# Kernel optimization log

Hardware: AMD Instinct MI355X
Metric: run time of the kernel (lower is better)

The kernel has to match this reference:

```python
import math
import jax, jax.numpy as jnp
from jax import lax
import numpy as np

D_MODEL = 1024
BATCH = 4
SEQ = 4096
DEPTH = 4

CHUNK = 64
S5_WIDTH = 512
S5_GROUP = 16
S5_GROUPS = S5_WIDTH // S5_GROUP
S5_STATE = 64
DT_MIN = 1e-3
DT_MAX = 1e-1
MLA_HEADS = 8
QK_NOPE = 64
QK_ROPE = 32
V_HEAD = 64
Q_LORA = 384
KV_LORA = 256
ROPE_THETA = 10000.0
Q_BLOCK = 128
SGU_WIDTH = 512
SGU_GROUPS = 4
SGU_CHUNK = 128
N_BRANCH = 3
BRANCH_WIDTH = 512
FF_HIDDEN = -(-8 * D_MODEL // (3 * 256)) * 256
DEEPNORM_ALPHA = (2 * DEPTH) ** 0.25
DEEPNORM_BETA = (8 * DEPTH) ** -0.25
LN_EPS = 1e-5
RMS_EPS = 1e-6
NEG_INF = -1e30
IN_WIDTHS = (S5_WIDTH, Q_LORA, KV_LORA, QK_ROPE, SGU_WIDTH, SGU_WIDTH, N_BRANCH * D_MODEL)
IN_OFFSETS = tuple(int(o) for o in np.cumsum(IN_WIDTHS)[:-1])
IN_WIDTH = sum(IN_WIDTHS)


def layer_norm(x, g, b):
    xf = x.astype(jnp.float32)
    mu = jnp.mean(xf, axis=-1, keepdims=True)
    var = jnp.mean(jnp.square(xf - mu), axis=-1, keepdims=True)
    return ((xf - mu) * lax.rsqrt(var + LN_EPS)).astype(x.dtype) * g + b


def rms_norm(x, g):
    xf = x.astype(jnp.float32)
    return (xf * lax.rsqrt(jnp.mean(xf * xf, axis=-1, keepdims=True) + RMS_EPS)).astype(x.dtype) * g


def rope(x, cos, sin):
    x1, x2 = jnp.split(x, 2, axis=-1)
    return jnp.concatenate([x1 * cos - x2 * sin, x2 * cos + x1 * sin], axis=-1)


def _complex_affine_combine(left, right):
    ar1, ai1, br1, bi1 = left
    ar2, ai2, br2, bi2 = right
    return (ar2 * ar1 - ai2 * ai1,
            ar2 * ai1 + ai2 * ar1,
            ar2 * br1 - ai2 * bi1 + br2,
            ar2 * bi1 + ai2 * br1 + bi2)


def s5_mixer(u, lam_re, lam_im, log_dt, b_re, b_im, c_re, c_im, d, w_glu, b_glu):
    f32 = jnp.float32
    bsz, seq, _ = u.shape
    uf = u.astype(f32)
    ug = uf.reshape(bsz, seq, S5_GROUPS, S5_GROUP)
    dt = jnp.exp(log_dt.astype(f32))[:, None]
    lr = lam_re.astype(f32)
    li = lam_im.astype(f32)
    mag = jnp.exp(lr * dt)
    a_re = mag * jnp.cos(li * dt)
    a_im = mag * jnp.sin(li * dt)
    den = lr * lr + li * li
    f_re = ((a_re - 1.0) * lr + a_im * li) / den
    f_im = (a_im * lr - (a_re - 1.0) * li) / den
    br = b_re.astype(f32)
    bi = b_im.astype(f32)
    bb_re = f_re[..., None] * br - f_im[..., None] * bi
    bb_im = f_re[..., None] * bi + f_im[..., None] * br
    bu_re = jnp.einsum('bsgc,gpc->bsgp', ug, bb_re)
    bu_im = jnp.einsum('bsgc,gpc->bsgp', ug, bb_im)
    a_re_t = jnp.broadcast_to(a_re, (1, seq) + a_re.shape)
    a_im_t = jnp.broadcast_to(a_im, (1, seq) + a_im.shape)
    _, _, h_re, h_im = lax.associative_scan(
        _complex_affine_combine, (a_re_t, a_im_t, bu_re, bu_im), axis=1)
    y = (jnp.einsum('bsgp,gcp->bsgc', h_re, c_re.astype(f32))
         - jnp.einsum('bsgp,gcp->bsgc', h_im, c_im.astype(f32)))
    y = y.reshape(bsz, seq, S5_WIDTH) + d.astype(f32) * uf
    z = jax.nn.gelu(y)
    out = z * jax.nn.sigmoid(z @ w_glu.astype(f32) + b_glu.astype(f32))
    return out.astype(u.dtype)


def mla_mixer(cq, ckv, k_pe, q_norm, w_q_up, kv_norm, w_kv_up, cos, sin):
    bsz, seq, _ = cq.shape
    q = (rms_norm(cq, q_norm) @ w_q_up).reshape(bsz, seq, MLA_HEADS, QK_NOPE + QK_ROPE)
    q_nope = q[..., :QK_NOPE]
    q_pe = rope(q[..., QK_NOPE:], cos[:, None, :], sin[:, None, :])
    kv = (rms_norm(ckv, kv_norm) @ w_kv_up).reshape(bsz, seq, MLA_HEADS, QK_NOPE + V_HEAD)
    k_nope = kv[..., :QK_NOPE]
    v = kv[..., QK_NOPE:]
    k_pe = rope(k_pe, cos, sin)
    n_blk = seq // Q_BLOCK
    scale = (QK_NOPE + QK_ROPE) ** -0.5
    q_nope_b = q_nope.reshape(bsz, n_blk, Q_BLOCK, MLA_HEADS, QK_NOPE).transpose(1, 0, 2, 3, 4)
    q_pe_b = q_pe.reshape(bsz, n_blk, Q_BLOCK, MLA_HEADS, QK_ROPE).transpose(1, 0, 2, 3, 4)
    key_chunk = jnp.arange(seq) // CHUNK

    def attend_block(args):
        blk, qn, qp = args
        s = (jnp.einsum('bqhd,bkhd->bhqk', qn, k_nope)
             + jnp.einsum('bqhr,bkr->bhqk', qp, k_pe))
        s = s.astype(jnp.float32) * scale
        q_chunk = (blk * Q_BLOCK + jnp.arange(Q_BLOCK)) // CHUNK
        mask = key_chunk[None, :] <= q_chunk[:, None]
        s = jnp.where(mask, s, NEG_INF)
        p = jax.nn.softmax(s, axis=-1).astype(v.dtype)
        return jnp.einsum('bhqk,bkhd->bqhd', p, v)

    o = lax.map(attend_block, (jnp.arange(n_blk), q_nope_b, q_pe_b))
    return o.transpose(1, 0, 2, 3, 4).reshape(bsz, seq, MLA_HEADS * V_HEAD)


def sgu_mixer(u, v, ln_g, ln_b, w_s, b_s):
    bsz, seq, _ = u.shape
    u = jax.nn.gelu(u)
    v = layer_norm(jax.nn.gelu(v), ln_g, ln_b)
    n_chunk = seq // SGU_CHUNK
    vg = v.reshape(bsz, n_chunk, SGU_CHUNK, SGU_GROUPS, SGU_WIDTH // SGU_GROUPS)
    pos_chunk = jnp.arange(SGU_CHUNK) // CHUNK
    mask = pos_chunk[None, :] <= pos_chunk[:, None]
    w = jnp.where(mask[None], w_s, 0.0)
    mixed = jnp.einsum('gij,bnjgc->bnigc', w, vg) + b_s.T[:, :, None]
    return u * mixed.reshape(bsz, seq, SGU_WIDTH)


def hybrid_mixer(h, w_in, b_in, lam_re, lam_im, log_dt, b_re, b_im, c_re, c_im, d, w_glu, b_glu,
                 q_norm, w_q_up, kv_norm, w_kv_up, sgu_g, sgu_b, w_s, b_s, w_branch, w_out, cos, sin):
    bsz, seq, _ = h.shape
    proj = h @ w_in + b_in
    u_s5, cq, ckv, k_pe, u_sgu, v_sgu, gate_logits = jnp.split(proj, IN_OFFSETS, axis=-1)
    y_s5 = s5_mixer(u_s5, lam_re, lam_im, log_dt, b_re, b_im, c_re, c_im, d, w_glu, b_glu)
    y_mla = mla_mixer(cq, ckv, k_pe, q_norm, w_q_up, kv_norm, w_kv_up, cos, sin)
    y_sgu = sgu_mixer(u_sgu, v_sgu, sgu_g, sgu_b, w_s, b_s)
    gates = jax.nn.sigmoid(gate_logits).reshape(bsz, seq, N_BRANCH, D_MODEL)
    merged = (gates[:, :, 0] * (y_s5 @ w_branch[0])
              + gates[:, :, 1] * (y_mla @ w_branch[1])
              + gates[:, :, 2] * (y_sgu @ w_branch[2]))
    return merged @ w_out


def swiglu(h, w_in, w_out):
    a, b = jnp.split(h @ w_in, 2, axis=-1)
    return (jax.nn.silu(a) * b) @ w_out


def setup_inputs(seed: int = 0) -> dict:
    key = jax.random.key(seed)
    ks = jax.random.split(key, 32)
    L = DEPTH

    def nrm(k, shape, std):
        return jax.random.normal(k, shape, jnp.float32) * std

    def gain(k, shape):
        return 1.0 + nrm(k, shape, 0.01)

    lam_im0 = jnp.broadcast_to(math.pi * jnp.arange(S5_STATE, dtype=jnp.float32), (L, S5_GROUPS, S5_STATE))
    return {
        'x': nrm(ks[0], (BATCH, SEQ, D_MODEL), 1.0),
        'c': nrm(ks[1], (BATCH, D_MODEL), 1.0),
        'w_ada': nrm(ks[2], (L, D_MODEL, 6 * D_MODEL), 0.02),
        'b_ada': nrm(ks[3], (L, 6 * D_MODEL), 0.01),
        'w_in': nrm(ks[4], (L, D_MODEL, IN_WIDTH), D_MODEL ** -0.5),
        'b_in': nrm(ks[5], (L, IN_WIDTH), 0.01),
        's5_lambda_re': -0.5 + nrm(ks[6], (L, S5_GROUPS, S5_STATE), 0.01),
        's5_lambda_im': lam_im0 + nrm(ks[7], (L, S5_GROUPS, S5_STATE), 0.01),
        's5_log_dt': jax.random.uniform(ks[8], (L, S5_GROUPS), jnp.float32, math.log(DT_MIN), math.log(DT_MAX)),
        's5_b_re': nrm(ks[9], (L, S5_GROUPS, S5_STATE, S5_GROUP), (2 * S5_GROUP) ** -0.5),
        's5_b_im': nrm(ks[10], (L, S5_GROUPS, S5_STATE, S5_GROUP), (2 * S5_GROUP) ** -0.5),
        's5_c_re': nrm(ks[11], (L, S5_GROUPS, S5_GROUP, S5_STATE), S5_STATE ** -0.5),
        's5_c_im': nrm(ks[12], (L, S5_GROUPS, S5_GROUP, S5_STATE), S5_STATE ** -0.5),
        's5_d': nrm(ks[13], (L, S5_WIDTH), 1.0),
        's5_w_glu': nrm(ks[14], (L, S5_WIDTH, S5_WIDTH), S5_WIDTH ** -0.5),
        's5_b_glu': nrm(ks[15], (L, S5_WIDTH), 0.01),
        'mla_q_norm': gain(ks[16], (L, Q_LORA)),
        'mla_w_q_up': nrm(ks[17], (L, Q_LORA, MLA_HEADS * (QK_NOPE + QK_ROPE)), Q_LORA ** -0.5),
        'mla_kv_norm': gain(ks[18], (L, KV_LORA)),
        'mla_w_kv_up': nrm(ks[19], (L, KV_LORA, MLA_HEADS * (QK_NOPE + V_HEAD)), KV_LORA ** -0.5),
        'sgu_ln_g': gain(ks[20], (L, SGU_WIDTH)),
        'sgu_ln_b': nrm(ks[21], (L, SGU_WIDTH), 0.01),
        'sgu_w_s': nrm(ks[22], (L, SGU_GROUPS, SGU_CHUNK, SGU_CHUNK), SGU_CHUNK ** -0.5),
        'sgu_b_s': gain(ks[23], (L, SGU_GROUPS, SGU_CHUNK)),
        'w_branch': nrm(ks[24], (L, N_BRANCH, BRANCH_WIDTH, D_MODEL), BRANCH_WIDTH ** -0.5),
        'w_out': nrm(ks[25], (L, D_MODEL, D_MODEL), DEEPNORM_BETA * D_MODEL ** -0.5),
        'ln1_g': gain(ks[26], (L, D_MODEL)),
        'ln1_b': nrm(ks[27], (L, D_MODEL), 0.01),
        'ffn_w_in': nrm(ks[28], (L, D_MODEL, 2 * FF_HIDDEN), D_MODEL ** -0.5),
        'ffn_w_out': nrm(ks[29], (L, FF_HIDDEN, D_MODEL), DEEPNORM_BETA * FF_HIDDEN ** -0.5),
        'ln2_g': gain(ks[30], (L, D_MODEL)),
        'ln2_b': nrm(ks[31], (L, D_MODEL), 0.01),
    }


def reference(x, c, w_ada, b_ada, w_in, b_in, s5_lambda_re, s5_lambda_im, s5_log_dt, s5_b_re, s5_b_im,
              s5_c_re, s5_c_im, s5_d, s5_w_glu, s5_b_glu, mla_q_norm, mla_w_q_up, mla_kv_norm, mla_w_kv_up,
              sgu_ln_g, sgu_ln_b, sgu_w_s, sgu_b_s, w_branch, w_out, ln1_g, ln1_b, ffn_w_in, ffn_w_out,
              ln2_g, ln2_b):
    seq = x.shape[1]
    inv_freq = 1.0 / (ROPE_THETA ** (jnp.arange(0, QK_ROPE, 2, dtype=jnp.float32) / QK_ROPE))
    ang = jnp.arange(seq, dtype=jnp.float32)[:, None] * inv_freq[None, :]
    cos = jnp.cos(ang).astype(x.dtype)
    sin = jnp.sin(ang).astype(x.dtype)
    c_act = jax.nn.silu(c)
    for l in range(DEPTH):
        ada = (c_act @ w_ada[l] + b_ada[l])[:, None, :]
        sh1, sc1, g1, sh2, sc2, g2 = jnp.split(ada, 6, axis=-1)
        h = x * (1.0 + sc1) + sh1
        y = hybrid_mixer(h, w_in[l], b_in[l], s5_lambda_re[l], s5_lambda_im[l], s5_log_dt[l],
                         s5_b_re[l], s5_b_im[l], s5_c_re[l], s5_c_im[l], s5_d[l], s5_w_glu[l], s5_b_glu[l],
                         mla_q_norm[l], mla_w_q_up[l], mla_kv_norm[l], mla_w_kv_up[l],
                         sgu_ln_g[l], sgu_ln_b[l], sgu_w_s[l], sgu_b_s[l], w_branch[l], w_out[l], cos, sin)
        x = layer_norm(DEEPNORM_ALPHA * x + (1.0 + g1) * y, ln1_g[l], ln1_b[l])
        h = x * (1.0 + sc2) + sh2
        f = swiglu(h, ffn_w_in[l], ffn_w_out[l])
        x = layer_norm(DEEPNORM_ALPHA * x + (1.0 + g2) * f, ln2_g[l], ln2_b[l])
    return x
```

## Files before the change

kernel.hip:

```cpp
#include <hip/hip_runtime.h>
#include <hip/hip_cooperative_groups.h>
#include <cstdint>
#include <cstdio>
namespace cg = cooperative_groups;

#define LAS __attribute__((address_space(3)))
typedef unsigned short bf16_t;
typedef short bf16x8 __attribute__((ext_vector_type(8)));
typedef float f32x4 __attribute__((ext_vector_type(4)));
typedef float f32x16 __attribute__((ext_vector_type(16)));
typedef unsigned u32x4 __attribute__((ext_vector_type(4)));
typedef unsigned u32x2 __attribute__((ext_vector_type(2)));

constexpr int SEQ = 4096, MTOK = 16384, DM = 1024, DEPTH = 4;
constexpr int INW = 5280, INP = 5376;
constexpr int O_US5 = 0, O_CQ = 512, O_CKV = 896, O_KPE = 1152, O_USGU = 1184, O_VSGU = 1696, O_GATE = 2208;
constexpr int FF = 2816, FF2 = 5632, QW = 768;
constexpr float ALPHA = 1.681792830507429f;
constexpr float QSCALE = 0.14724444602590306f;
constexpr int LDS_PHASE = 135168;
constexpr int LDS_BYTES = LDS_PHASE + 16;

constexpr size_t al256(size_t x) { return (x + 255) & ~(size_t)255; }
constexpr size_t WS_W_IN = 0;
// ... 147 lines not shown
#pragma unroll
                for (int m = 0; m < 4; ++m)
#pragma unroll
                    for (int n = 0; n < 2; ++n) acc[a][b][m][n] = (f32x4){0.f, 0.f, 0.f, 0.f};
        cur = nxt; cA = nA; cB = nB; ++ui;
        if (wr == 1) PG8_BAR;
    }
    PG8_WAIT_V(0);
    PG8_BAR;
#undef PG8_SA
#undef PG8_SB
#undef PG8_STAGE
#undef PG8_LDA
#undef PG8_LDB
#undef PG8_MMA
#undef PG8_WAIT_V
#undef PG8_WAIT_L
#undef PG8_BAR
#undef PG8_SCHED
}
}
using pg8::Unit;
typedef f32x4 AccT[2][2][4][2];

__device__ __forceinline__ u32x4 pack8(const f32x4 a, const f32x4 b) { u32x4 w; w.x = cvt_pk_bf16(a[0], a[1]); w.y = cvt_pk_bf16(a[2], a[3]); w.z = cvt_pk_bf16(b[0], b[1]); w.w = cvt_pk_bf16(b[2], b[3]); return w; }
__device__ __forceinline__ void unpack8(const u32x4 w, f32x4& a, f32x4& b) { a = (f32x4){bflo(w.x), bfhi(w.x), bflo(w.y), bfhi(w.y)}; b = (f32x4){bflo(w.z), bfhi(w.z), bflo(w.w), bfhi(w.w)}; }

struct EpiProj { static constexpr bool PERM = true;
    bf16_t* O; const float* bias;
    __device__ __forceinline__ void operator()(const AccT& acc, const Unit& u, int wr, int wc, int fr, int fq) const {
        const int row0 = u.pm * 256 + wr * 64 + fr, col0 = u.pn * 256 + wc * 32 + 8 * fq;
#pragma unroll
        for (int bj = 0; bj < 2; ++bj) { const f32x4 b0 = *(const f32x4*)(bias + col0 + bj * 128), b1 = *(const f32x4*)(bias + col0 + bj * 128 + 4);
#pragma unroll
            for (int ai = 0; ai < 2; ++ai)
#pragma unroll
                for (int m = 0; m < 4; ++m) { bf16_t* p = O + (size_t)(row0 + ai * 128 + m * 16) * INP + col0 + bj * 128;
                    *(u32x4*)p = pack8(acc[ai][bj][m][0] + b0, acc[ai][bj][m][1] + b1); } }
    }
};
struct EpiQ { static constexpr bool PERM = true;
    bf16_t* Q; const float* rstd;
    __device__ __forceinline__ void operator()(const AccT& acc, const Unit& u, int wr, int wc, int fr, int fq) const {
        const int row0 = u.pm * 256 + wr * 64 + fr, col0 = u.pn * 256 + wc * 32 + 8 * fq;
#pragma unroll
        for (int ai = 0; ai < 2; ++ai)
#pragma unroll
            for (int m = 0; m < 4; ++m) { const int row = row0 + ai * 128 + m * 16; const float sc = rstd[row] * QSCALE;
#pragma unroll
                for (int bj = 0; bj < 2; ++bj) *(u32x4*)(Q + (size_t)row * QW + col0 + bj * 128) = pack8(acc[ai][bj][m][0] * sc, acc[ai][bj][m][1] * sc); }
    }
};
struct EpiKV { static constexpr bool PERM = true;
    bf16_t* Kf; bf16_t* Vn; const float* rstd;
    __device__ __forceinline__ void operator()(const AccT& acc, const Unit& u, int wr, int wc, int fr, int fq) const {
        const int row0 = u.pm * 256 + wr * 64 + fr;
#pragma unroll
        for (int ai = 0; ai < 2; ++ai)
#pragma unroll
            for (int m = 0; m < 4; ++m) { const int row = row0 + ai * 128 + m * 16; const float sc = rstd[row];
#pragma unroll
                for (int bj = 0; bj < 2; ++bj) { const int n0 = u.pn * 256 + bj * 128 + wc * 32 + 8 * fq; const u32x4 w = pack8(acc[ai][bj][m][0] * sc, acc[ai][bj][m][1] * sc);
                    if (u.pn < 2) *(u32x4*)(Kf + (size_t)row * QW + (n0 >> 6) * 96 + (n0 & 63)) = w;
                    else *(u32x4*)(Vn + (size_t)row * 512 + (n0 - 512)) = w; } }
    }
};
struct EpiGlu { static constexpr bool PERM = true;
    const bf16_t* Z; bf16_t* O; const float* bias;
    __device__ __forceinline__ void operator()(const AccT& acc, const Unit& u, int wr, int wc, int fr, int fq) const {
        const int row0 = u.pm * 256 + wr * 64 + fr, col0 = u.pn * 256 + wc * 32 + 8 * fq;
#pragma unroll
        for (int bj = 0; bj < 2; ++bj) { const int col = col0 + bj * 128; const f32x4 b0 = *(const f32x4*)(bias + col), b1 = *(const f32x4*)(bias + col + 4);
#pragma unroll
            for (int ai = 0; ai < 2; ++ai)
#pragma unroll
                for (int m = 0; m < 4; ++m) { const int row = row0 + ai * 128 + m * 16; f32x4 z0, z1; unpack8(*(const u32x4*)(Z + (size_t)row * 512 + col), z0, z1);
                    f32x4 a0 = acc[ai][bj][m][0] + b0, a1 = acc[ai][bj][m][1] + b1;
#pragma unroll
                    for (int j = 0; j < 4; ++j) { a0[j] = z0[j] * sigmoidf_(a0[j]); a1[j] = z1[j] * sigmoidf_(a1[j]); }
                    *(u32x4*)(O + (size_t)row * INP + O_US5 + col) = pack8(a0, a1); asm volatile("" ::: "memory"); } }
    }
};
template <int MODE> struct EpiBranch { static constexpr bool PERM = true;
    const bf16_t* gate; float* macc; bf16_t* merged;
    __device__ __forceinline__ void operator()(const AccT& acc, const Unit& u, int wr, int wc, int fr, int fq) const {
        const int row0 = u.pm * 256 + wr * 64 + fr, col0 = u.pn * 256 + wc * 32 + 8 * fq;
#pragma unroll
        for (int ai = 0; ai < 2; ++ai)
#pragma unroll
            for (int m = 0; m < 4; ++m) { const int row = row0 + ai * 128 + m * 16;
#pragma unroll
                for (int bj = 0; bj < 2; ++bj) { const int col = col0 + bj * 128; f32x4 g0, g1; unpack8(*(const u32x4*)(gate + (size_t)row * INP + col), g0, g1);
                    f32x4 a0 = acc[ai][bj][m][0], a1 = acc[ai][bj][m][1];
#pragma unroll
                    for (int j = 0; j < 4; ++j) { a0[j] *= sigmoidf_(g0[j]); a1[j] *= sigmoidf_(g1[j]); }
                    float* mp = macc + (size_t)row * DM + col;
                    if (MODE >= 1) { a0 += *(const f32x4*)mp; a1 += *(const f32x4*)(mp + 4); }
                    if (MODE <= 1) { *(f32x4*)mp = a0; *(f32x4*)(mp + 4) = a1; }
                    else *(u32x4*)(merged + (size_t)row * DM + col) = pack8(a0, a1); asm volatile("" ::: "memory"); } }
    }
};
struct EpiRes { static constexpr bool PERM = false;
    const float* xres; float* pre; const float* gate;
    __device__ __forceinline__ void operator()(const AccT& acc, const Unit& u, int wr, int wc, int fr, int fq) const {
        const int row0 = u.pm * 256 + wr * 64 + fr, col0 = u.pn * 256 + wc * 32 + 4 * fq; const int b = (u.pm * 256) >> 12;
#pragma unroll
        for (int bj = 0; bj < 2; ++bj)
#pragma unroll
            for (int n = 0; n < 2; ++n) { const int col = col0 + bj * 128 + n * 16; const f32x4 gv = *(const f32x4*)(gate + b * 6144 + col) + 1.0f;
#pragma unroll
                for (int ai = 0; ai < 2; ++ai)
#pragma unroll
                    for (int m = 0; m < 4; ++m) { const size_t off = (size_t)(row0 + ai * 128 + m * 16) * DM + col;
                        const f32x4 xv = *(const f32x4*)(xres + off); *(f32x4*)(pre + off) = xv * ALPHA + gv * acc[ai][bj][m][n]; if (m & 1) asm volatile("" ::: "memory"); } }
    }
};
struct EpiFfn1 { static constexpr bool PERM = true;
    bf16_t* H;
    __device__ __forceinline__ void operator()(const AccT& acc, const Unit& u, int wr, int wc, int fr, int fq) const {
        const int row0 = u.pm * 256 + wr * 64 + fr, hc0 = u.pn * 128 + wc * 16 + 4 * fq;
#pragma unroll
        for (int ai = 0; ai < 2; ++ai)
#pragma unroll
            for (int m = 0; m < 4; ++m) { const int row = row0 + ai * 128 + m * 16;
#pragma unroll
                for (int bj = 0; bj < 2; ++bj) { const f32x4 a = acc[ai][bj][m][0], bb = acc[ai][bj][m][1]; u32x2 w;
                    w.x = cvt_pk_bf16(siluf_(a[0]) * bb[0], siluf_(a[1]) * bb[1]); w.y = cvt_pk_bf16(siluf_(a[2]) * bb[2], siluf_(a[3]) * bb[3]);
                    *(u32x2*)(H + (size_t)row * FF + hc0 + bj * 64) = w; } }
    }
};

#define XB_TMO      128
#define XB_XCNT(j)  (256  + 64 * (j))
#define XB_XSUB(j)  (1280 + 64 * (j))
#define XB_XGEN(j)  (2304 + 64 * (j))
#define XB_TOP      3328
#define XB_TOPGEN   3392
#define XCD_BAR_WORDS 3456
#define XB_SPIN_CAP (1u << 18)

__device__ __forceinline__ unsigned xb_ld(unsigned* p)              { return __hip_atomic_load(p, __ATOMIC_RELAXED, __HIP_MEMORY_SCOPE_AGENT); }
__device__ __forceinline__ unsigned xb_add(unsigned* p, unsigned v) { return __hip_atomic_fetch_add(p, v, __ATOMIC_RELAXED, __HIP_MEMORY_SCOPE_AGENT); }
__device__ __forceinline__ unsigned xb_xcc_id() { return (unsigned)__builtin_amdgcn_s_getreg((3 << 11) | 20) & 0xFu; }
#define XB_SPIN(cond, bar) do { unsigned _sp = 0; while (cond) { __builtin_amdgcn_s_sleep(1); \
    if ((++_sp & 255u) == 0u) { if (xb_ld(&(bar)[XB_TMO])) break; if (_sp > XB_SPIN_CAP) { atomicAdd(&(bar)[XB_TMO], 1u); break; } } } } while (0)

struct XcdBarrier {
    unsigned* bar; unsigned x;
    volatile LAS unsigned* st;
};

__device__ __forceinline__ XcdBarrier xcd_barrier_post(unsigned* bar, volatile LAS unsigned* st) {
    XcdBarrier b; b.bar = bar; b.x = xb_xcc_id(); b.st = st;
    if (threadIdx.x == 0) (void)xb_add(&bar[XB_XCNT(b.x)], 1u);
    return b;
}
__device__ __forceinline__ void xcd_barrier_complete(unsigned* bar, unsigned x, unsigned& nloc, unsigned& nx) {
    const unsigned G = gridDim.x * gridDim.y * gridDim.z;
    unsigned sum, cnt, mine, sp = 0u;
    for (;;) {
        sum = 0u; cnt = 0u; mine = 0u;
#pragma unroll
        for (unsigned j = 0; j < 16; ++j) { const unsigned c = xb_ld(&bar[XB_XCNT(j)]); sum += c; cnt += (c > 0u) ? 1u : 0u; mine = (j == x) ? c : mine; }
        if (sum == G) break;
        __builtin_amdgcn_s_sleep(1);
        if ((++sp & 255u) == 0u) { if (xb_ld(&bar[XB_TMO])) break; if (sp > XB_SPIN_CAP) { atomicAdd(&bar[XB_TMO], 1u); break; } }
    }
    nloc = mine > 0u ? mine : 1u; nx = cnt > 0u ? cnt : 1u;
}

__device__ __forceinline__ void xcd_barrier(const XcdBarrier& b) {
    asm volatile("s_waitcnt vmcnt(0)" ::: "memory");
    __syncthreads();
    if (threadIdx.x == 0) {
        unsigned* bar = b.bar;
        __builtin_amdgcn_s_waitcnt(0);
        unsigned nloc = b.st[0], nx = b.st[1];
        if (nloc == 0u) { xcd_barrier_complete(bar, b.x, nloc, nx); b.st[0] = nloc; b.st[1] = nx; }
        const unsigned old = xb_add(&bar[XB_XSUB(b.x)], 1u);
        const unsigned gen = old / nloc;
        if (old + 1u == (gen + 1u) * nloc) {
            __builtin_amdgcn_fence(__ATOMIC_RELEASE, "agent");
// ... 111 lines not shown
    __syncthreads();
    for (int u = blockIdx.x; u < 4 * 96; u += gridDim.x) {
        const int l = u / 96, n = (u % 96) * 64 + lane;
        const float* w = C.in(2) + (size_t)l * 1024 * 6144 + n;
        float a0 = 0.f, a1 = 0.f, a2 = 0.f, a3 = 0.f;
        for (int k = wid * 128; k < wid * 128 + 128; ++k) { const float wv = w[(size_t)k * 6144]; a0 += cact[k] * wv; a1 += cact[1024 + k] * wv; a2 += cact[2048 + k] * wv; a3 += cact[3072 + k] * wv; }
        red[(wid * 4 + 0) * 64 + lane] = a0; red[(wid * 4 + 1) * 64 + lane] = a1; red[(wid * 4 + 2) * 64 + lane] = a2; red[(wid * 4 + 3) * 64 + lane] = a3;
        __syncthreads();
        if (tid < 256) { const int b = tid >> 6; float s = 0.f;
#pragma unroll
            for (int w8 = 0; w8 < 8; ++w8) s += red[(w8 * 4 + b) * 64 + lane];
            C.ada()[(size_t)(l * 4 + b) * 6144 + n] = s + C.in(3)[(size_t)l * 6144 + n]; }
        __syncthreads();
    }
    for (int i = blockIdx.x * 512 + tid; i < 4096 * 16; i += gridDim.x * 512) { const float ang = (float)(i >> 4) * INV_FREQ[i & 15]; float s, c; sincos_rr(ang, s, c); C.cosT()[i] = c; C.sinT()[i] = s; }
}
__device__ __forceinline__ void mod_x0(const Ctx& C) {
    const float* x = C.in(0);
    for (size_t i = (size_t)blockIdx.x * 512 + threadIdx.x; i < (size_t)MTOK * DM / 4; i += (size_t)gridDim.x * 512) {
        const size_t e = i * 4; const int row = (int)(e >> 10), col = (int)(e & 1023), b = row >> 12;
        const f32x4 xv = *(const f32x4*)(x + e), sh = *(const f32x4*)(C.ada() + b * 6144 + col), sc = *(const f32x4*)(C.ada() + b * 6144 + 1024 + col);
        const f32x4 h = xv * (sc + 1.0f) + sh; u32x2 w; w.x = cvt_pk_bf16(h[0], h[1]); w.y = cvt_pk_bf16(h[2], h[3]); *(u32x2*)(C.hb() + e) = w;
    }
}
__device__ __forceinline__ void ln_pass(const float* pre, const float* g, const float* bta, float* xout, bf16_t* hb, const float* sh, const float* sc) {
    const int lane = threadIdx.x & 63, wid = threadIdx.x >> 6;
    for (int row = blockIdx.x * 8 + wid; row < MTOK; row += gridDim.x * 8) {
        const float* p = pre + (size_t)row * DM; f32x4 v[4]; float s = 0.f;
#pragma unroll
        for (int i = 0; i < 4; ++i) { v[i] = *(const f32x4*)(p + i * 256 + lane * 4); s += (v[i][0] + v[i][1]) + (v[i][2] + v[i][3]); }
        const float mean = wave_sum(s) * (1.0f / 1024.0f); float q = 0.f;
#pragma unroll
        for (int i = 0; i < 4; ++i) { const f32x4 d = v[i] - mean; q += (d[0] * d[0] + d[1] * d[1]) + (d[2] * d[2] + d[3] * d[3]); }
        const float rstd = rsqrtf(wave_sum(q) * (1.0f / 1024.0f) + 1e-5f); const int b = row >> 12;
#pragma unroll
        for (int i = 0; i < 4; ++i) { const int col = i * 256 + lane * 4; const f32x4 xn = (v[i] - mean) * rstd * *(const f32x4*)(g + col) + *(const f32x4*)(bta + col);
            *(f32x4*)(xout + (size_t)row * DM + col) = xn;
            if (hb) { const f32x4 h = xn * (*(const f32x4*)(sc + b * 6144 + col) + 1.0f) + *(const f32x4*)(sh + b * 6144 + col); u32x2 w; w.x = cvt_pk_bf16(h[0], h[1]); w.y = cvt_pk_bf16(h[2], h[3]); *(u32x2*)(hb + (size_t)row * DM + col) = w; } }
    }
}
__device__ __forceinline__ void token_prepass(const Ctx& C) {
    const int lane = threadIdx.x & 63, wid = threadIdx.x >> 6;
    for (int row = blockIdx.x * 8 + wid; row < MTOK; row += gridDim.x * 8) {
        const bf16_t* pr = C.proj() + (size_t)row * INP;
        float ss = 0.f;
        if (lane < 48) { f32x4 a, b; unpack8(*(const u32x4*)(pr + O_CQ + lane * 8), a, b); ss = (a[0] * a[0] + a[1] * a[1]) + (a[2] * a[2] + a[3] * a[3]) + (b[0] * b[0] + b[1] * b[1]) + (b[2] * b[2] + b[3] * b[3]); }
        const float rq = rsqrtf(wave_sum(ss) * (1.0f / 384.0f) + 1e-6f);
        ss = 0.f;
        if (lane < 32) { f32x4 a, b; unpack8(*(const u32x4*)(pr + O_CKV + lane * 8), a, b); ss = (a[0] * a[0] + a[1] * a[1]) + (a[2] * a[2] + a[3] * a[3]) + (b[0] * b[0] + b[1] * b[1]) + (b[2] * b[2] + b[3] * b[3]); }
        const float rkv = rsqrtf(wave_sum(ss) * (1.0f / 256.0f) + 1e-6f);
        f32x4 a, b; unpack8(*(const u32x4*)(pr + O_VSGU + lane * 8), a, b);
#pragma unroll
        for (int j = 0; j < 4; ++j) { a[j] = geluf_(a[j]); b[j] = geluf_(b[j]); }
        const float mean = wave_sum((a[0] + a[1]) + (a[2] + a[3]) + (b[0] + b[1]) + (b[2] + b[3])) * (1.0f / 512.0f);
        a = a - mean; b = b - mean;
        const float var = wave_sum((a[0] * a[0] + a[1] * a[1]) + (a[2] * a[2] + a[3] * a[3]) + (b[0] * b[0] + b[1] * b[1]) + (b[2] * b[2] + b[3] * b[3])) * (1.0f / 512.0f);
        if (lane == 0) { C.rstd_q()[row] = rq; C.rstd_kv()[row] = rkv; C.sgu_mean()[row] = mean; C.sgu_rstd()[row] = rsqrtf(var + 1e-5f); }
        if (lane < 16) { const float x1 = bf2f(pr[O_KPE + lane]), x2 = bf2f(pr[O_KPE + 16 + lane]); const int pos = row & (SEQ - 1); const float cs = C.cosT()[pos * 16 + lane], sn = C.sinT()[pos * 16 + lane];
            const bf16_t o1 = f2bf(x1 * cs - x2 * sn), o2 = f2bf(x2 * cs + x1 * sn); bf16_t* kp = C.kf() + (size_t)row * QW + 64 + lane;
#pragma unroll
            for (int h = 0; h < 8; ++h) { kp[h * 96] = o1; kp[h * 96 + 16] = o2; } }
    }
}
__device__ __forceinline__ void sgu_phase(const Ctx& C, int l, LAS unsigned char* lds) {
    int tid = threadIdx.x; asm volatile("" : "+v"(tid));
    const int lane = tid & 63, wid = tid >> 6, fr = lane & 15, fq = lane >> 4;
    const float* ln_g = C.in(20) + l * 512; const float* ln_b = C.in(21) + l * 512; const float* b_s = C.in(23) + l * 512;
    for (int u = blockIdx.x; u < 512; u += gridDim.x) {
        const int n = u >> 2, g = u & 3, r0 = n * 128, c0 = g * 128;
#pragma unroll
        for (int i = 0; i < 4; ++i) { const int p = tid + 512 * i, j = p & 127, cp = p >> 7; const size_t row = r0 + j;
            f32x4 a, b; unpack8(*(const u32x4*)(C.proj() + row * INP + O_VSGU + c0 + cp * 8), a, b);
            const float mean = C.sgu_mean()[row], rstd = C.sgu_rstd()[row]; const f32x4 g0 = *(const f32x4*)(ln_g + c0 + cp * 8), g1 = *(const f32x4*)(ln_g + c0 + cp * 8 + 4), b0 = *(const f32x4*)(ln_b + c0 + cp * 8), b1 = *(const f32x4*)(ln_b + c0 + cp * 8 + 4);
#pragma unroll
            for (int e = 0; e < 4; ++e) { *(LAS bf16_t*)(lds + (cp * 8 + e) * 272 + j * 2) = f2bf((geluf_(a[e]) - mean) * rstd * g0[e] + b0[e]);
                                          *(LAS bf16_t*)(lds + (cp * 8 + 4 + e) * 272 + j * 2) = f2bf((geluf_(b[e]) - mean) * rstd * g1[e] + b1[e]); } }
        __syncthreads();
        bf16x8 af[4];
#pragma unroll
        for (int ks = 0; ks < 4; ++ks) af[ks] = *(const bf16x8*)(C.sguw() + (size_t)(g * 128 + 16 * wid + fr) * 128 + ks * 32 + fq * 8);
#pragma unroll
        for (int nt = 0; nt < 8; ++nt) { f32x4 acc = {0.f, 0.f, 0.f, 0.f};
#pragma unroll
            for (int ks = 0; ks < 4; ++ks) { const bf16x8 bfr = *(const LAS bf16x8*)(lds + (nt * 16 + fr) * 272 + (ks * 32 + fq * 8) * 2); acc = __builtin_amdgcn_mfma_f32_16x16x32_bf16(af[ks], bfr, acc, 0, 0, 0); }
#pragma unroll
            for (int r = 0; r < 4; ++r) { const int i = 16 * wid + 4 * fq + r; bf16_t* pu = C.proj() + (size_t)(r0 + i) * INP + O_USGU + c0 + nt * 16 + fr;
                *pu = f2bf(geluf_(bf2f(*pu)) * (acc[r] + b_s[g * 128 + i])); } }
        __syncthreads();
    }
}
template <bool FINAL> __device__ __forceinline__ void s5_phase(const Ctx& C, int l, LAS unsigned char* lds) {
    int tid = threadIdx.x; asm volatile("" : "+v"(tid));
    const int lane = tid & 63, wid = __builtin_amdgcn_readfirstlane(tid >> 6), r32 = lane & 31, hi = lane >> 5, fr = lane & 15, fq = lane >> 4;
    LAS unsigned char* wl = lds + wid * 16896;
    const float* dvec = C.in(13) + l * 512;
    for (int wu = blockIdx.x * 8 + wid; wu < 8192; wu += gridDim.x * 8) {
        const int m = wu >> 5, g = wu & 31, p = lane;
        const float are = C.s5a()[(g * 64 + p) * 2], aim = C.s5a()[(g * 64 + p) * 2 + 1];
        float hre = 0.f, him = 0.f;
        if (FINAL) { const int k = m & 63, mb = m - k; const float a64r = C.s5a64()[(g * 64 + p) * 2], a64i = C.s5a64()[(g * 64 + p) * 2 + 1];
            for (int j = 0; j < k; ++j) { const float* e = C.ebuf() + ((size_t)(mb + j) * 32 + g) * 128 + p; const float er = e[0], ei = e[64];
                const float nr = a64r * hre - a64i * him + er, ni = a64r * him + a64i * hre + ei; hre = nr; him = ni; } }
        bf16x8 bfr[4];
#pragma unroll
        for (int pt = 0; pt < 4; ++pt) bfr[pt] = *(const bf16x8*)(C.s5bb() + (size_t)(g * 128 + pt * 32 + r32) * 16 + hi * 8);
        for (int half = 0; half < 2; ++half) {
            const int t0 = m * 64 + half * 32;
            const bf16x8 afr = *(const bf16x8*)(C.proj() + (size_t)(t0 + r32) * INP + O_US5 + g * 16 + hi * 8);
#pragma unroll
            for (int pt = 0; pt < 4; ++pt) { f32x16 d = {}; d = __builtin_amdgcn_mfma_f32_32x32x16_bf16(afr, bfr[pt], d, 0, 0, 0);
#pragma unroll
                for (int r = 0; r < 16; ++r) { const int t = 8 * (r >> 2) + 4 * hi + (r & 3); *(LAS float*)(wl + t * 528 + (pt * 32 + r32) * 4) = d[r]; } }
            asm volatile("s_waitcnt lgkmcnt(0)" ::: "memory");
#pragma unroll
            for (int t = 0; t < 32; ++t) { const float br = *(const LAS float*)(wl + t * 528 + p * 4), bi = *(const LAS float*)(wl + t * 528 + 256 + p * 4);
                const float nr = are * hre - aim * him + br, ni = are * him + aim * hre + bi; hre = nr; him = ni;
                if (FINAL) { *(LAS bf16_t*)(wl + t * 528 + p * 2) = f2bf(nr); *(LAS bf16_t*)(wl + t * 528 + 128 + p * 2) = f2bf(ni); } }
            if (FINAL) {
                asm volatile("s_waitcnt lgkmcnt(0)" ::: "memory");
#pragma unroll
                for (int tt = 0; tt < 2; ++tt) { f32x4 acc = {0.f, 0.f, 0.f, 0.f};
#pragma unroll
                    for (int ks = 0; ks < 4; ++ks) { const bf16x8 a = *(const LAS bf16x8*)(wl + (tt * 16 + fr) * 528 + (ks * 32 + fq * 8) * 2);
                        const bf16x8 b = *(const bf16x8*)(C.s5cm() + (size_t)(g * 16 + fr) * 128 + ks * 32 + fq * 8); acc = __builtin_amdgcn_mfma_f32_16x16x32_bf16(a, b, acc, 0, 0, 0); }
                    const int c = g * 16 + fr; const float dd = dvec[c];
#pragma unroll
                    for (int r = 0; r < 4; ++r) { const size_t tok = (size_t)(t0 + tt * 16 + 4 * fq + r); const float uu = bf2f(C.proj()[tok * INP + O_US5 + c]);
                        C.zb()[tok * 512 + c] = f2bf(geluf_(acc[r] + dd * uu)); } }
                asm volatile("s_waitcnt lgkmcnt(0)" ::: "memory");
            }
        }
        if (!FINAL) { float* e = C.ebuf() + ((size_t)m * 32 + g) * 128 + p; e[0] = hre; e[64] = him; }
    }
}
__device__ __forceinline__ void attn_unit(const Ctx& C, int b, int h, int qb, LAS unsigned char* lds, bool dummy = false) {
    int tid = threadIdx.x; asm volatile("" : "+v"(tid));
    const int lane = tid & 63, wid = __builtin_amdgcn_readfirstlane(tid >> 6), r32 = lane & 31, hi = lane >> 5;
    const int NT = 4 * qb + 4, cw = 4 * qb + (wid >> 1);
    const size_t qrow = (size_t)b * SEQ + 256 * qb + 32 * wid + r32;
    bf16x8 qf[6];
#pragma unroll
    for (int ds = 0; ds < 4; ++ds) qf[ds] = *(const bf16x8*)(C.qb() + qrow * QW + h * 64 + ds * 16 + hi * 8);
    {
      f32x4 a0, a1, b0, b1; unpack8(*(const u32x4*)(C.qb() + qrow * QW + 512 + h * 32 + hi * 8), a0, a1); unpack8(*(const u32x4*)(C.qb() + qrow * QW + 512 + h * 32 + 16 + hi * 8), b0, b1);
      const int pos = (int)(qrow & (SEQ - 1)); const float* cp = C.cosT() + pos * 16 + hi * 8; const float* sp = C.sinT() + pos * 16 + hi * 8;
      const f32x4 c0 = *(const f32x4*)cp, c1 = *(const f32x4*)(cp + 4), s0 = *(const f32x4*)sp, s1 = *(const f32x4*)(sp + 4);
      qf[4] = __builtin_bit_cast(bf16x8, pack8(a0 * c0 - b0 * s0, a1 * c1 - b1 * s1)); qf[5] = __builtin_bit_cast(bf16x8, pack8(b0 * c0 + a0 * s0, b1 * c1 + a1 * s1)); }
    f32x16 o0 = {}, o1 = {}; float mrun = -1e30f, lrun = 0.f;
    const bf16_t* kbase = C.kf() + (size_t)b * SEQ * QW + h * 96;
    const bf16_t* vbase = C.vt() + (size_t)b * SEQ * 512 + h * 64;
    const int kk0 = tid / 12, pc0 = tid % 12, p1 = 512 + tid, kk1 = p1 / 12, pc1 = p1 % 12; const bool has1 = tid < 256;
    u32x4 kr0, kr1 = {0u, 0u, 0u, 0u}, vr;
#define ATT_LOAD(t) do { kr0 = *(const u32x4*)(kbase + (size_t)((t) * 64 + kk0) * QW + pc0 * 8); if (has1) kr1 = *(const u32x4*)(kbase + (size_t)((t) * 64 + kk1) * QW + pc1 * 8); \
        vr = *(const u32x4*)(vbase + (size_t)((t) * 64 + lane) * 512 + wid * 8); } while (0)
#define ATT_STORE(bf) do { LAS unsigned char* bb_ = lds + (bf) * 22016; *(LAS u32x4*)(bb_ + kk0 * 208 + pc0 * 16) = kr0; if (has1) *(LAS u32x4*)(bb_ + kk1 * 208 + pc1 * 16) = kr1; \
        LAS unsigned char* vv_ = bb_ + 13312 + (wid * 8) * 136 + lane * 2; \
        *(LAS bf16_t*)(vv_) = (bf16_t)vr.x; *(LAS bf16_t*)(vv_ + 136) = (bf16_t)(vr.x >> 16); *(LAS bf16_t*)(vv_ + 2 * 136) = (bf16_t)vr.y; *(LAS bf16_t*)(vv_ + 3 * 136) = (bf16_t)(vr.y >> 16); \
        *(LAS bf16_t*)(vv_ + 4 * 136) = (bf16_t)vr.z; *(LAS bf16_t*)(vv_ + 5 * 136) = (bf16_t)(vr.z >> 16); *(LAS bf16_t*)(vv_ + 6 * 136) = (bf16_t)vr.w; *(LAS bf16_t*)(vv_ + 7 * 136) = (bf16_t)(vr.w >> 16); } while (0)
    ATT_LOAD(0); ATT_STORE(0); __syncthreads();
    for (int t = 0; t < NT; ++t) {
        if (t + 1 < NT) ATT_LOAD(t + 1);
        if (t <= cw) {
            const LAS unsigned char* kb = lds + (t & 1) * 22016; const LAS unsigned char* vb = kb + 13312;
            f32x16 p0 = {}, p1v = {};
#pragma unroll
            for (int ds = 0; ds < 6; ++ds) { const bf16x8 a0 = *(const LAS bf16x8*)(kb + r32 * 208 + (ds * 16 + hi * 8) * 2), a1 = *(const LAS bf16x8*)(kb + (32 + r32) * 208 + (ds * 16 + hi * 8) * 2);
                p0 = __builtin_amdgcn_mfma_f32_32x32x16_bf16(a0, qf[ds], p0, 0, 0, 0); p1v = __builtin_amdgcn_mfma_f32_32x32x16_bf16(a1, qf[ds], p1v, 0, 0, 0); }
            float mx = fmaxf(p0[0], p1v[0]);
#pragma unroll
            for (int r = 1; r < 16; ++r) mx = fmaxf(mx, fmaxf(p0[r], p1v[r]));
            mx = fmaxf(mx, __shfl_xor(mx, 32));
            const float mn = fmaxf(mrun, mx), alpha = fexp2(mrun - mn); mrun = mn;
            float rs = 0.f;
#pragma unroll
            for (int r = 0; r < 16; ++r) { p0[r] = fexp2(p0[r] - mn); p1v[r] = fexp2(p1v[r] - mn); rs += p0[r] + p1v[r]; }
            lrun = lrun * alpha + rs;
#pragma unroll
            for (int r = 0; r < 16; ++r) { o0[r] *= alpha; o1[r] *= alpha; }
            bf16x8 pf[4];
            { u32x4 w;
              w.x = cvt_pk_bf16(p0[0], p0[1]); w.y = cvt_pk_bf16(p0[2], p0[3]); w.z = cvt_pk_bf16(p0[4], p0[5]); w.w = cvt_pk_bf16(p0[6], p0[7]); pf[0] = __builtin_bit_cast(bf16x8, w);
              w.x = cvt_pk_bf16(p0[8], p0[9]); w.y = cvt_pk_bf16(p0[10], p0[11]); w.z = cvt_pk_bf16(p0[12], p0[13]); w.w = cvt_pk_bf16(p0[14], p0[15]); pf[1] = __builtin_bit_cast(bf16x8, w);
              w.x = cvt_pk_bf16(p1v[0], p1v[1]); w.y = cvt_pk_bf16(p1v[2], p1v[3]); w.z = cvt_pk_bf16(p1v[4], p1v[5]); w.w = cvt_pk_bf16(p1v[6], p1v[7]); pf[2] = __builtin_bit_cast(bf16x8, w);
              w.x = cvt_pk_bf16(p1v[8], p1v[9]); w.y = cvt_pk_bf16(p1v[10], p1v[11]); w.z = cvt_pk_bf16(p1v[12], p1v[13]); w.w = cvt_pk_bf16(p1v[14], p1v[15]); pf[3] = __builtin_bit_cast(bf16x8, w); }
#pragma unroll
            for (int ks = 0; ks < 4; ++ks) {
                { const u32x2 lo = *(const LAS u32x2*)(vb + r32 * 136 + (16 * ks + 4 * hi) * 2), hh = *(const LAS u32x2*)(vb + r32 * 136 + (16 * ks + 8 + 4 * hi) * 2);
                  const u32x4 w = {lo.x, lo.y, hh.x, hh.y}; o0 = __builtin_amdgcn_mfma_f32_32x32x16_bf16(__builtin_bit_cast(bf16x8, w), pf[ks], o0, 0, 0, 0); }
                { const u32x2 lo = *(const LAS u32x2*)(vb + (32 + r32) * 136 + (16 * ks + 4 * hi) * 2), hh = *(const LAS u32x2*)(vb + (32 + r32) * 136 + (16 * ks + 8 + 4 * hi) * 2);
                  const u32x4 w = {lo.x, lo.y, hh.x, hh.y}; o1 = __builtin_amdgcn_mfma_f32_32x32x16_bf16(__builtin_bit_cast(bf16x8, w), pf[ks], o1, 0, 0, 0); }
            }
        }
        if (t + 1 < NT) ATT_STORE((t + 1) & 1);
        __syncthreads();
    }
#undef ATT_LOAD
#undef ATT_STORE
    const float linv = 1.0f / (lrun + __shfl_xor(lrun, 32));
    bf16_t* op = C.qb() + qrow * QW + h * 64 + 4 * hi;
    if (dummy && linv != 123.456f) return;
#pragma unroll
    for (int g4 = 0; g4 < 4; ++g4) {
        u32x2 w; w.x = cvt_pk_bf16(o0[4 * g4] * linv, o0[4 * g4 + 1] * linv); w.y = cvt_pk_bf16(o0[4 * g4 + 2] * linv, o0[4 * g4 + 3] * linv); *(u32x2*)(op + 8 * g4) = w;
        w.x = cvt_pk_bf16(o1[4 * g4] * linv, o1[4 * g4 + 1] * linv); w.y = cvt_pk_bf16(o1[4 * g4 + 2] * linv, o1[4 * g4 + 3] * linv); *(u32x2*)(op + 32 + 8 * g4) = w;
    }
}
__device__ __forceinline__ void attn_phase(const Ctx& C, LAS unsigned char* lds) {
    for (int pi = blockIdx.x; pi < 256; pi += gridDim.x) {
        const int xcd = pi & 7, k = pi >> 3, bh = xcd * 4 + (k >> 3), j = k & 7, b = bh >> 3, h = bh & 7;
        if ((PROBE_MASK >> 1) & 1) { attn_unit(C, b, h, 15 - j, lds, true); attn_unit(C, b, h, j, lds, true); }
        attn_unit(C, b, h, 15 - j, lds);
        attn_unit(C, b, h, j, lds);
    }
}

__global__ void __launch_bounds__(512, 2) fwd_megakernel(Params P) {
    extern __shared__ __attribute__((aligned(16))) unsigned char lds_raw[];
    LAS unsigned char* lds = (LAS unsigned char*)lds_raw;
    cg::grid_group grid = cg::this_grid();
    if (threadIdx.x < 4) ((LAS unsigned*)(lds + LDS_PHASE))[threadIdx.x] = 0u;
    __syncthreads();
    (void)xcd_barrier_post((unsigned*)(mk_ctx().wsb() + WS_BAR), (volatile LAS unsigned*)(lds + LDS_PHASE));
#define GSYNC() do { XcdBarrier xb_; xb_.bar = (unsigned*)(mk_ctx().wsb() + WS_BAR); xb_.x = xb_xcc_id(); xb_.st = (volatile LAS unsigned*)(lds + LDS_PHASE); xcd_barrier(xb_); } while (0)
    const int G = gridDim.x, cid = blockIdx.x;

    { NEWCTX;
#if !defined(NO_CONV)
      convert_layer(C, 0, lds);
#endif
    }
    { NEWCTX;
#if !defined(NO_ADA)
      ada_tables(C, lds);
#endif
    }
    grid.sync();
    { NEWCTX; mod_x0(C); }
    GSYNC();

#pragma unroll 1
    for (int l = 0; l < DEPTH; ++l) {
        pg8::StaticOrder S;
        { NEWCTX; pg8::Gemm g{C.hb(), C.w_in(), MTOK, INP, 1024, 1024}; S.init(MTOK, INP, G, cid); EpiProj E{C.proj(), C.b_inp()}; REP(0) pg8::gemm_phase(lds, g, S, E); }
        GSYNC();
        { NEWCTX;
#if !defined(NO_PRE)
          REP(3) token_prepass(C);
#endif
        }
        GSYNC();
        { NEWCTX; pg8::Gemm g{C.proj() + O_CQ, C.w_q(), MTOK, 768, 384, INP}; S.init(MTOK, 768, G, cid); EpiQ E{C.qb(), C.rstd_q()}; REP(0) pg8::gemm_phase(lds, g, S, E); }
        { NEWCTX; pg8::Gemm g{C.proj() + O_CKV, C.w_kv(), MTOK, 1024, 256, INP}; S.init(MTOK, 1024, G, cid); EpiKV E{C.kf(), C.vt(), C.rstd_kv()}; REP(0) pg8::gemm_phase(lds, g, S, E); }
        __syncthreads();
        { NEWCTX;
#if !defined(NO_SGU)
          sgu_phase(C, l, lds);
#endif
        }
        { NEWCTX;
#if !defined(NO_S5)
          REP(2) s5_phase<false>(C, l, lds);
#endif
        }
        GSYNC();
        { NEWCTX;
#if !defined(NO_ATT)
          attn_phase(C, lds);
#endif
        }
        __syncthreads();
        { NEWCTX;
#if !defined(NO_S5)
          REP(2) s5_phase<true>(C, l, lds);
#endif
        }
        GSYNC();
        { NEWCTX; pg8::Gemm g{C.zb(), C.w_glu(), MTOK, 512, 512, 512}; S.init(MTOK, 512, G, cid); EpiGlu E{C.zb(), C.proj(), C.in(15) + l * 512}; REP(0) pg8::gemm_phase(lds, g, S, E); }
        GSYNC();
        S.init(MTOK, 1024, G, cid);
        { NEWCTX; pg8::Gemm g{C.proj() + O_US5, C.w_br(), MTOK, 1024, 512, INP}; EpiBranch<0> E{C.proj() + O_GATE, C.pre(), C.merged()}; REP(0) pg8::gemm_phase(lds, g, S, E); }
        { NEWCTX; pg8::Gemm g{C.qb(), C.w_br() + (size_t)1024 * 512, MTOK, 1024, 512, QW}; EpiBranch<1> E{C.proj() + O_GATE + 1024, C.pre(), C.merged()}; REP(0) pg8::gemm_phase(lds, g, S, E); }
        { NEWCTX; pg8::Gemm g{C.proj() + O_USGU, C.w_br() + (size_t)2 * 1024 * 512, MTOK, 1024, 512, INP}; EpiBranch<2> E{C.proj() + O_GATE + 2048, C.pre(), C.merged()}; REP(0) pg8::gemm_phase(lds, g, S, E); }
        GSYNC();
        { NEWCTX; const float* xres = (l == 0) ? C.in(0) : C.xcur();
          pg8::Gemm g{C.merged(), C.w_out(), MTOK, 1024, 1024, 1024}; EpiRes E{xres, C.pre(), C.ada() + (size_t)l * 4 * 6144 + 2048}; REP(0) pg8::gemm_phase(lds, g, S, E); }
        GSYNC();
        { NEWCTX; const float* ada_l = C.ada() + (size_t)l * 4 * 6144; REP(3) ln_pass(C.pre(), C.in(26) + l * 1024, C.in(27) + l * 1024, C.xcur(), C.hb(), ada_l + 3072, ada_l + 4096); }
        GSYNC();
        { NEWCTX; pg8::Gemm g{C.hb(), C.w_f1(), MTOK, FF2, 1024, 1024}; pg8::StaticOrder S2; S2.init(MTOK, FF2, G, cid); EpiFfn1 E{C.hid()}; REP(0) pg8::gemm_phase(lds, g, S2, E); }
        GSYNC();
        { NEWCTX; pg8::Gemm g{C.hid(), C.w_f2(), MTOK, 1024, FF, FF}; EpiRes E{C.xcur(), C.pre(), C.ada() + (size_t)l * 4 * 6144 + 5120}; REP(0) pg8::gemm_phase(lds, g, S, E); }
        GSYNC();
        if (l + 1 < DEPTH) {
            { NEWCTX; const float* ada_n = C.ada() + (size_t)(l + 1) * 4 * 6144; REP(3) ln_pass(C.pre(), C.in(30) + l * 1024, C.in(31) + l * 1024, C.xcur(), C.hb(), ada_n, ada_n + 1024); }
            __syncthreads();
            { NEWCTX;
#if !defined(NO_CONV)
              REP(4) convert_layer(C, l + 1, lds);
#endif
            }
        } else { NEWCTX; ln_pass(C.pre(), C.in(30) + l * 1024, C.in(31) + l * 1024, C.out(), nullptr, nullptr, nullptr); }
        GSYNC();
    }
}

extern "C" void kernel_launch(void* const* d_in, const int* in_sizes, int n_in, void* d_out, int out_size, void* d_ws, size_t ws_size, hipStream_t stream) {
    static int grid_blocks = 0;
    if (grid_blocks == 0) {
        if (n_in != 32 || out_size != MTOK * DM || ws_size < WS_END) { fprintf(stderr, "kernel_launch: unexpected problem (n_in %d out %d ws %zu need %zu)\n", n_in, out_size, ws_size, (size_t)WS_END); grid_blocks = -1; return; }
        int dev = 0, cus = 0, per_cu = 0;
        hipGetDevice(&dev);
        hipDeviceGetAttribute(&cus, hipDeviceAttributeMultiprocessorCount, dev);
        hipFuncSetAttribute((const void*)fwd_megakernel, hipFuncAttributeMaxDynamicSharedMemorySize, LDS_BYTES);
        hipOccupancyMaxActiveBlocksPerMultiprocessor(&per_cu, (const void*)fwd_megakernel, 512, LDS_BYTES);
        if (per_cu < 1) per_cu = 1;
        grid_blocks = cus * per_cu;
        (void)hipGetLastError();
    }
    if (grid_blocks < 0) return;
    (void)hipMemsetAsync((unsigned char*)d_ws + WS_BAR, 0, 16384, stream);
    Params p{};
    for (int i = 0; i < 32; ++i) p.in[i] = (const float*)d_in[i];
    p.out = (float*)d_out; p.ws = (unsigned char*)d_ws;
    void* args[] = {&p};
    hipError_t e = hipLaunchCooperativeKernel((const void*)fwd_megakernel, dim3(grid_blocks), dim3(512), args, LDS_BYTES, stream);
    if (e != hipSuccess) fprintf(stderr, "cooperative launch failed: %s (grid %d)\n", hipGetErrorString(e), grid_blocks);
}
```

Baseline: 5.004 ms.

## Accumulate branch merges in bf16, vectorize SGU/S5 epilogues, batch S5 carry loads

```diff
diff --git a/kernel.hip b/kernel.hip
--- a/kernel.hip
+++ b/kernel.hip
@@ -253,7 +253,7 @@
     }
 };
 template <int MODE> struct EpiBranch { static constexpr bool PERM = true;
-    const bf16_t* gate; float* macc; bf16_t* merged;
+    const bf16_t* gate; bf16_t* merged;
     __device__ __forceinline__ void operator()(const AccT& acc, const Unit& u, int wr, int wc, int fr, int fq) const {
         const int row0 = u.pm * 256 + wr * 64 + fr, col0 = u.pn * 256 + wc * 32 + 8 * fq;
 #pragma unroll
@@ -265,10 +265,9 @@
                     f32x4 a0 = acc[ai][bj][m][0], a1 = acc[ai][bj][m][1];
 #pragma unroll
                     for (int j = 0; j < 4; ++j) { a0[j] *= sigmoidf_(g0[j]); a1[j] *= sigmoidf_(g1[j]); }
-                    float* mp = macc + (size_t)row * DM + col;
-                    if (MODE >= 1) { a0 += *(const f32x4*)mp; a1 += *(const f32x4*)(mp + 4); }
-                    if (MODE <= 1) { *(f32x4*)mp = a0; *(f32x4*)(mp + 4) = a1; }
-                    else *(u32x4*)(merged + (size_t)row * DM + col) = pack8(a0, a1); asm volatile("" ::: "memory"); } }
+                    bf16_t* mp = merged + (size_t)row * DM + col;
+                    if (MODE >= 1) { f32x4 p0, p1; unpack8(*(const u32x4*)mp, p0, p1); a0 += p0; a1 += p1; }
+                    *(u32x4*)mp = pack8(a0, a1); asm volatile("" ::: "memory"); } }
     }
 };
 struct EpiRes { static constexpr bool PERM = false;
@@ -546,10 +545,11 @@
 #pragma unroll
         for (int nt = 0; nt < 8; ++nt) { f32x4 acc = {0.f, 0.f, 0.f, 0.f};
 #pragma unroll
-            for (int ks = 0; ks < 4; ++ks) { const bf16x8 bfr = *(const LAS bf16x8*)(lds + (nt * 16 + fr) * 272 + (ks * 32 + fq * 8) * 2); acc = __builtin_amdgcn_mfma_f32_16x16x32_bf16(af[ks], bfr, acc, 0, 0, 0); }
-#pragma unroll
-            for (int r = 0; r < 4; ++r) { const int i = 16 * wid + 4 * fq + r; bf16_t* pu = C.proj() + (size_t)(r0 + i) * INP + O_USGU + c0 + nt * 16 + fr;
-                *pu = f2bf(geluf_(bf2f(*pu)) * (acc[r] + b_s[g * 128 + i])); } }
+            for (int ks = 0; ks < 4; ++ks) { const bf16x8 bfr = *(const LAS bf16x8*)(lds + (nt * 16 + fr) * 272 + (ks * 32 + fq * 8) * 2); acc = __builtin_amdgcn_mfma_f32_16x16x32_bf16(bfr, af[ks], acc, 0, 0, 0); }
+            { const int i = 16 * wid + fr; const float bs = b_s[g * 128 + i]; bf16_t* pu = C.proj() + (size_t)(r0 + i) * INP + O_USGU + c0 + nt * 16 + 4 * fq;
+              const u32x2 uw = *(const u32x2*)pu; u32x2 yw;
+              yw.x = cvt_pk_bf16(geluf_(bflo(uw.x)) * (acc[0] + bs), geluf_(bfhi(uw.x)) * (acc[1] + bs)); yw.y = cvt_pk_bf16(geluf_(bflo(uw.y)) * (acc[2] + bs), geluf_(bfhi(uw.y)) * (acc[3] + bs));
+              *(u32x2*)pu = yw; } }
         __syncthreads();
     }
 }
@@ -563,8 +563,13 @@
         const float are = C.s5a()[(g * 64 + p) * 2], aim = C.s5a()[(g * 64 + p) * 2 + 1];
         float hre = 0.f, him = 0.f;
         if (FINAL) { const int k = m & 63, mb = m - k; const float a64r = C.s5a64()[(g * 64 + p) * 2], a64i = C.s5a64()[(g * 64 + p) * 2 + 1];
-            for (int j = 0; j < k; ++j) { const float* e = C.ebuf() + ((size_t)(mb + j) * 32 + g) * 128 + p; const float er = e[0], ei = e[64];
-                const float nr = a64r * hre - a64i * him + er, ni = a64r * him + a64i * hre + ei; hre = nr; him = ni; } }
+            const float* eb = C.ebuf() + ((size_t)mb * 32 + g) * 128 + p;
+            for (int jb = k - ((k + 7) & ~7); jb < k; jb += 8) {
+                float er[8], ei[8];
+#pragma unroll
+                for (int i = 0; i < 8; ++i) { const int j = jb + i; const float* e = eb + (size_t)(j < 0 ? 0 : j) * 4096; er[i] = e[0]; ei[i] = e[64]; if (j < 0) { er[i] = 0.f; ei[i] = 0.f; } }
+#pragma unroll
+                for (int i = 0; i < 8; ++i) { const float nr = a64r * hre - a64i * him + er[i], ni = a64r * him + a64i * hre + ei[i]; hre = nr; him = ni; } } }
         bf16x8 bfr[4];
 #pragma unroll
         for (int pt = 0; pt < 4; ++pt) bfr[pt] = *(const bf16x8*)(C.s5bb() + (size_t)(g * 128 + pt * 32 + r32) * 16 + hi * 8);
@@ -586,11 +591,11 @@
                 for (int tt = 0; tt < 2; ++tt) { f32x4 acc = {0.f, 0.f, 0.f, 0.f};
 #pragma unroll
                     for (int ks = 0; ks < 4; ++ks) { const bf16x8 a = *(const LAS bf16x8*)(wl + (tt * 16 + fr) * 528 + (ks * 32 + fq * 8) * 2);
-                        const bf16x8 b = *(const bf16x8*)(C.s5cm() + (size_t)(g * 16 + fr) * 128 + ks * 32 + fq * 8); acc = __builtin_amdgcn_mfma_f32_16x16x32_bf16(a, b, acc, 0, 0, 0); }
-                    const int c = g * 16 + fr; const float dd = dvec[c];
-#pragma unroll
-                    for (int r = 0; r < 4; ++r) { const size_t tok = (size_t)(t0 + tt * 16 + 4 * fq + r); const float uu = bf2f(C.proj()[tok * INP + O_US5 + c]);
-                        C.zb()[tok * 512 + c] = f2bf(geluf_(acc[r] + dd * uu)); } }
+                        const bf16x8 b = *(const bf16x8*)(C.s5cm() + (size_t)(g * 16 + fr) * 128 + ks * 32 + fq * 8); acc = __builtin_amdgcn_mfma_f32_16x16x32_bf16(b, a, acc, 0, 0, 0); }
+                    const int c = g * 16 + 4 * fq; const f32x4 dd = *(const f32x4*)(dvec + c); const size_t tok = (size_t)(t0 + tt * 16 + fr);
+                    const u32x2 uw = *(const u32x2*)(C.proj() + tok * INP + O_US5 + c);
+                    u32x2 zw; zw.x = cvt_pk_bf16(geluf_(acc[0] + dd[0] * bflo(uw.x)), geluf_(acc[1] + dd[1] * bfhi(uw.x))); zw.y = cvt_pk_bf16(geluf_(acc[2] + dd[2] * bflo(uw.y)), geluf_(acc[3] + dd[3] * bfhi(uw.y)));
+                    *(u32x2*)(C.zb() + tok * 512 + c) = zw; }
                 asm volatile("s_waitcnt lgkmcnt(0)" ::: "memory");
             }
         }
@@ -742,9 +747,9 @@
         { NEWCTX; pg8::Gemm g{C.zb(), C.w_glu(), MTOK, 512, 512, 512}; S.init(MTOK, 512, G, cid); EpiGlu E{C.zb(), C.proj(), C.in(15) + l * 512}; REP(0) pg8::gemm_phase(lds, g, S, E); }
         GSYNC();
         S.init(MTOK, 1024, G, cid);
-        { NEWCTX; pg8::Gemm g{C.proj() + O_US5, C.w_br(), MTOK, 1024, 512, INP}; EpiBranch<0> E{C.proj() + O_GATE, C.pre(), C.merged()}; REP(0) pg8::gemm_phase(lds, g, S, E); }
-        { NEWCTX; pg8::Gemm g{C.qb(), C.w_br() + (size_t)1024 * 512, MTOK, 1024, 512, QW}; EpiBranch<1> E{C.proj() + O_GATE + 1024, C.pre(), C.merged()}; REP(0) pg8::gemm_phase(lds, g, S, E); }
-        { NEWCTX; pg8::Gemm g{C.proj() + O_USGU, C.w_br() + (size_t)2 * 1024 * 512, MTOK, 1024, 512, INP}; EpiBranch<2> E{C.proj() + O_GATE + 2048, C.pre(), C.merged()}; REP(0) pg8::gemm_phase(lds, g, S, E); }
+        { NEWCTX; pg8::Gemm g{C.proj() + O_US5, C.w_br(), MTOK, 1024, 512, INP}; EpiBranch<0> E{C.proj() + O_GATE, C.merged()}; REP(0) pg8::gemm_phase(lds, g, S, E); }
+        { NEWCTX; pg8::Gemm g{C.qb(), C.w_br() + (size_t)1024 * 512, MTOK, 1024, 512, QW}; EpiBranch<1> E{C.proj() + O_GATE + 1024, C.merged()}; REP(0) pg8::gemm_phase(lds, g, S, E); }
+        { NEWCTX; pg8::Gemm g{C.proj() + O_USGU, C.w_br() + (size_t)2 * 1024 * 512, MTOK, 1024, 512, INP}; EpiBranch<2> E{C.proj() + O_GATE + 2048, C.merged()}; REP(0) pg8::gemm_phase(lds, g, S, E); }
         GSYNC();
         { NEWCTX; const float* xres = (l == 0) ? C.in(0) : C.xcur();
           pg8::Gemm g{C.merged(), C.w_out(), MTOK, 1024, 1024, 1024}; EpiRes E{xres, C.pre(), C.ada() + (size_t)l * 4 * 6144 + 2048}; REP(0) pg8::gemm_phase(lds, g, S, E); }
```

After: 4.771 ms. 1.05x faster.
